# Kernel optimization log

Measured on AMD Instinct MI355X. Metric: run time of the kernel, lower is better.

Reference implementation:

```python
"""Hybrid autoregressive decoder trunk of DEPTH layers with parallel head groups (Hymba-style).

Each layer:
  adaLN: (shift, scale, gate) x 2 = silu(c) @ W_ada + b_ada          c: (BATCH, D_MODEL)
  mixer sub-layer: h = RMSNorm(x) * (1 + scale_a) + shift_a
    one combined input projection h @ W_in, columns partitioned into
      GLA group  : q, k, v, output gate, low-rank decay input  (4 heads, dk=64, dv=128)
      MLA group  : q latent, kv latent, shared rotary key        (4 heads, nope=128, rope=64, v=128)
    GLA: gated linear attention with data-dependent diagonal decay, chunked (chunk 64), head RMSNorm + swish gate
    MLA: low-rank q / kv compression with latent RMSNorm, decoupled rotary key shared over heads,
         per-head QK RMSNorm, causal softmax attention swept in 128-query blocks
    concat [GLA heads | MLA heads] -> one output projection; x += gate_a * out
  channel sub-layer: h = RMSNorm(x) * (1 + scale_f) + shift_f; x += gate_f * (relu(h W1)^2 W2)
Inputs: x (BATCH, SEQ, D_MODEL) f32, c (BATCH, D_MODEL) f32, positions (BATCH, SEQ) int32,
        per-layer weights stacked on a leading DEPTH axis.
Output: (BATCH, SEQ, D_MODEL).
"""
import jax, jax.numpy as jnp
from jax import lax

D_MODEL = 1024
BATCH = 4
SEQ = 8192
DEPTH = 2

GLA_HEADS = 4
GLA_DK = 64
GLA_DV = 128
GLA_GATE_RANK = 16
GLA_TAU = 16.0
GLA_CHUNK = 64
MLA_HEADS = 4
MLA_NOPE = 128
MLA_ROPE = 64
MLA_V = 128
MLA_Q_RANK = 256
MLA_KV_RANK = 128
ROPE_THETA = 10000.0
ATTN_BLOCK = 128
D_GLA = GLA_HEADS * GLA_DV
D_MLA = MLA_HEADS * MLA_V
D_MIX = D_GLA + D_MLA
D_FF = 4 * D_MODEL
N_MOD = 6
RMS_EPS = 1e-6
IN_SIZES = (GLA_HEADS * GLA_DK, GLA_HEADS * GLA_DK, D_GLA, D_GLA, GLA_GATE_RANK,
            MLA_Q_RANK, MLA_KV_RANK, MLA_ROPE)
D_IN = sum(IN_SIZES)


def split_cols(t, sizes):
    idx = []
    acc = 0
    for s in sizes[:-1]:
        acc += s
        idx.append(acc)
    return jnp.split(t, idx, axis=-1)


def rms_norm(x, gain=None):
    xf = x.astype(jnp.float32)
    y = xf * lax.rsqrt(jnp.mean(xf * xf, axis=-1, keepdims=True) + RMS_EPS)
    if gain is not None:
        y = y * gain.astype(jnp.float32)
    return y.astype(x.dtype)


def rope_tables(positions):
    inv_freq = ROPE_THETA ** (-jnp.arange(0, MLA_ROPE, 2, dtype=jnp.float32) / MLA_ROPE)
    ang = positions.astype(jnp.float32)[..., None] * inv_freq
    return jnp.cos(ang), jnp.sin(ang)


def apply_rope(t, cos, sin):
    t = t.astype(jnp.float32)
    half = t.shape[-1] // 2
    t1, t2 = t[..., :half], t[..., half:]
    return jnp.concatenate([t1 * cos - t2 * sin, t2 * cos + t1 * sin], axis=-1)


def gla_chunked(q, k, v, log_a):
    """Causal gated linear attention. q, k, log_a: (B, S, H, dk); v: (B, S, H, dv).
    S_t = diag(alpha_t) S_{t-1} + k_t^T v_t ;  o_t = q_t S_t   (evaluated chunkwise)."""
    B, S, H, dk = q.shape
    dv = v.shape[-1]
    C = GLA_CHUNK
    N = S // C

    def to_chunks(t):
        return t.reshape(B, N, C, H, t.shape[-1]).transpose(1, 0, 3, 2, 4)

    causal = jnp.tril(jnp.ones((C, C), dtype=bool))

    def step(state, inp):
        qc, kc, vc, gc = inp
        b = jnp.cumsum(gc, axis=2)
        o_inter = jnp.einsum('bhcd,bhde->bhce', qc * jnp.exp(b), state)
        diff = b[:, :, :, None, :] - b[:, :, None, :, :]
        decay = jnp.exp(jnp.where(causal[:, :, None], diff, -jnp.inf))
        attn = jnp.sum(qc[:, :, :, None, :] * kc[:, :, None, :, :] * decay, axis=-1)
        o_intra = jnp.einsum('bhij,bhje->bhie', attn, vc)
        b_last = b[:, :, -1:, :]
        k_dec = kc * jnp.exp(b_last - b)
        state = jnp.exp(b_last[:, :, 0, :])[..., None] * state + jnp.einsum('bhcd,bhce->bhde', k_dec, vc)
        return state, o_inter + o_intra

    state0 = jnp.zeros((B, H, dk, dv), dtype=jnp.float32)
    _, o = lax.scan(step, state0, (to_chunks(q), to_chunks(k), to_chunks(v), to_chunks(log_a)))
    return o.transpose(1, 0, 3, 2, 4).reshape(B, S, H, dv)


def mla_attention(q_nope, q_pe, k_nope, k_pe, v):
    """Causal softmax attention over 128-query blocks.
    q_nope (B,S,H,NOPE), q_pe (B,S,H,ROPE), k_nope (B,S,H,NOPE), k_pe (B,S,ROPE) shared, v (B,S,H,V)."""
    B, S, H, _ = q_nope.shape
    NB = S // ATTN_BLOCK
    scale = (MLA_NOPE + MLA_ROPE) ** -0.5
    key_idx = jnp.arange(S)

    def blocks(t):
        return t.reshape(B, NB, ATTN_BLOCK, *t.shape[2:]).swapaxes(0, 1)

    def one_block(args):
        qn, qp, blk = args
        s = (jnp.einsum('bqhd,bkhd->bhqk', qn, k_nope).astype(jnp.float32)
             + jnp.einsum('bqhr,bkr->bhqk', qp, k_pe).astype(jnp.float32)) * scale
        q_idx = blk * ATTN_BLOCK + jnp.arange(ATTN_BLOCK)
        mask = key_idx[None, :] <= q_idx[:, None]
        p = jax.nn.softmax(jnp.where(mask, s, -jnp.inf), axis=-1)
        return jnp.einsum('bhqk,bkhe->bqhe', p.astype(v.dtype), v)

    out = lax.map(one_block, (blocks(q_nope), blocks(q_pe), jnp.arange(NB)))
    return out.swapaxes(0, 1).reshape(B, S, H, v.shape[-1])


def hybrid_mixer(h, cos, sin, w_in, w_gate_up, b_gate, gla_out_norm, q_a_norm, w_q_up,
                 kv_a_norm, w_kv_up, q_norm_nope, k_norm_nope, q_norm_rope, k_norm_rope, w_out):
    B, S, _ = h.shape
    proj = h @ w_in
    g_q, g_k, g_v, g_o, g_a, m_q, m_kv, m_kpe = split_cols(proj, IN_SIZES)

    q = g_q.reshape(B, S, GLA_HEADS, GLA_DK).astype(jnp.float32) * (GLA_DK ** -0.5)
    k = g_k.reshape(B, S, GLA_HEADS, GLA_DK).astype(jnp.float32)
    v = g_v.reshape(B, S, GLA_HEADS, GLA_DV).astype(jnp.float32)
    log_a = jax.nn.log_sigmoid((g_a @ w_gate_up + b_gate).astype(jnp.float32)) / GLA_TAU
    log_a = log_a.reshape(B, S, GLA_HEADS, GLA_DK)
    o = gla_chunked(q, k, v, log_a)
    o = rms_norm(o, gla_out_norm) * jax.nn.silu(g_o.reshape(B, S, GLA_HEADS, GLA_DV).astype(jnp.float32))
    gla_out = o.reshape(B, S, D_GLA).astype(h.dtype)

    qh = (rms_norm(m_q, q_a_norm) @ w_q_up).reshape(B, S, MLA_HEADS, MLA_NOPE + MLA_ROPE)
    q_nope, q_pe = qh[..., :MLA_NOPE], qh[..., MLA_NOPE:]
    q_nope = rms_norm(q_nope, q_norm_nope)
    q_pe = apply_rope(rms_norm(q_pe, q_norm_rope), cos[:, :, None, :], sin[:, :, None, :])
    kv = (rms_norm(m_kv, kv_a_norm) @ w_kv_up).reshape(B, S, MLA_HEADS, MLA_NOPE + MLA_V)
    k_nope, mv = kv[..., :MLA_NOPE], kv[..., MLA_NOPE:]
    k_nope = rms_norm(k_nope, k_norm_nope)
    k_pe = apply_rope(rms_norm(m_kpe, k_norm_rope), cos, sin)
    mla_out = mla_attention(q_nope, q_pe, k_nope, k_pe, mv).reshape(B, S, D_MLA)

    mixed = jnp.concatenate([gla_out, mla_out.astype(gla_out.dtype)], axis=-1)
    return mixed @ w_out


def setup_inputs(seed: int = 0) -> dict:
    key = jax.random.key(seed)
    ks = jax.random.split(key, 24)
    f32 = jnp.float32

    def w(k, shape, fan_in):
        return jax.random.normal(k, shape, f32) * (fan_in ** -0.5)

    def gain(k, shape):
        return 1.0 + 0.02 * jax.random.normal(k, shape, f32)

    x = jax.random.normal(ks[0], (BATCH, SEQ, D_MODEL), f32)
    c = jax.random.normal(ks[1], (BATCH, D_MODEL), f32)
    offsets = jax.random.randint(ks[2], (BATCH, 1), 0, 1024, dtype=jnp.int32)
    positions = (offsets + jnp.arange(SEQ, dtype=jnp.int32)[None, :]).astype(jnp.int32)
    return {
        'x': x,
        'c': c,
        'positions': positions,
        'w_ada': w(ks[3], (DEPTH, D_MODEL, N_MOD * D_MODEL), D_MODEL),
        'b_ada': 0.02 * jax.random.normal(ks[4], (DEPTH, N_MOD * D_MODEL), f32),
        'w_in': w(ks[5], (DEPTH, D_MODEL, D_IN), D_MODEL),
        'w_gate_up': w(ks[6], (DEPTH, GLA_GATE_RANK, GLA_HEADS * GLA_DK), GLA_GATE_RANK),
        'b_gate': 0.1 * jax.random.normal(ks[7], (DEPTH, GLA_HEADS * GLA_DK), f32),
        'gla_out_norm': gain(ks[8], (DEPTH, GLA_DV)),
        'q_a_norm': gain(ks[9], (DEPTH, MLA_Q_RANK)),
        'w_q_up': w(ks[10], (DEPTH, MLA_Q_RANK, MLA_HEADS * (MLA_NOPE + MLA_ROPE)), MLA_Q_RANK),
        'kv_a_norm': gain(ks[11], (DEPTH, MLA_KV_RANK)),
        'w_kv_up': w(ks[12], (DEPTH, MLA_KV_RANK, MLA_HEADS * (MLA_NOPE + MLA_V)), MLA_KV_RANK),
        'q_norm_nope': gain(ks[13], (DEPTH, MLA_NOPE)),
        'k_norm_nope': gain(ks[14], (DEPTH, MLA_NOPE)),
        'q_norm_rope': gain(ks[15], (DEPTH, MLA_ROPE)),
        'k_norm_rope': gain(ks[16], (DEPTH, MLA_ROPE)),
        'w_out': w(ks[17], (DEPTH, D_MIX, D_MODEL), D_MIX),
        'w_mlp_up': w(ks[18], (DEPTH, D_MODEL, D_FF), D_MODEL),
        'w_mlp_down': w(ks[19], (DEPTH, D_FF, D_MODEL), D_FF),
    }


def reference(x, c, positions, w_ada, b_ada, w_in, w_gate_up, b_gate, gla_out_norm, q_a_norm,
              w_q_up, kv_a_norm, w_kv_up, q_norm_nope, k_norm_nope, q_norm_rope, k_norm_rope,
              w_out, w_mlp_up, w_mlp_down):
    cos, sin = rope_tables(positions)
    cond = jax.nn.silu(c)
    for l in range(DEPTH):
        mod = (cond @ w_ada[l] + b_ada[l])[:, None, :]
        shift_a, scale_a, gate_a, shift_f, scale_f, gate_f = jnp.split(mod, N_MOD, axis=-1)
        h = rms_norm(x) * (1.0 + scale_a) + shift_a
        mix = hybrid_mixer(h, cos, sin, w_in[l], w_gate_up[l], b_gate[l], gla_out_norm[l],
                           q_a_norm[l], w_q_up[l], kv_a_norm[l], w_kv_up[l], q_norm_nope[l],
                           k_norm_nope[l], q_norm_rope[l], k_norm_rope[l], w_out[l])
        x = x + gate_a * mix
        h = rms_norm(x) * (1.0 + scale_f) + shift_f
        x = x + gate_f * (jnp.square(jax.nn.relu(h @ w_mlp_up[l])) @ w_mlp_down[l])
    return x
```

## Files before the change

### kernel.hip

```cpp
#include <hip/hip_runtime.h>
#include <hip/hip_bf16.h>
#include <hip/hip_cooperative_groups.h>
#include <cstdio>
#include <cstdint>
#include <cmath>
namespace cg = cooperative_groups;
#define LAS __attribute__((address_space(3)))
__device__ __forceinline__ int opaque_tid() { int t = threadIdx.x; asm volatile("" : "+v"(t)); return t; }
__device__ __forceinline__ int opaque_int(int v) { asm volatile("" : "+s"(v)); return v; }
namespace pg8 {
#define PG8_LAS __attribute__((address_space(3)))
typedef unsigned short bf16_t;
typedef short bf16x8 __attribute__((ext_vector_type(8)));
typedef float f32x4 __attribute__((ext_vector_type(4)));
typedef unsigned u32x4 __attribute__((ext_vector_type(4)));
constexpr int BM = 256, BK = 64, HALF = 128, HTB = HALF * BK * 2  , STAGE_BYTES = 8 * HTB, NXCD = 8, WGM = 8;

__host__ __device__ __forceinline__ int lds_byte(int r, int c) { const int st = (r >> 4) * 2 + (c >> 5), rr = r & 15, cc = c & 31, ob = rr * 64 + cc * 2; return st * 1024 + (ob ^ (((ob >> 9) & 1) << 5)); }
__host__ __device__ __forceinline__ void stage_rc(int b, int& R, int& C) { const int st = b / 1024, sb = b % 1024, swz = sb ^ (((sb >> 9) & 1) << 5); R = (st >> 1) * 16 + swz / 64; C = (st & 1) * 32 + (swz % 64) / 2; }
__host__ __device__ __forceinline__ int perm32(int rho) { const int n = rho >> 4, i = rho & 15; return 8 * (i >> 2) + 4 * n + (i & 3); }

struct Unit { int pm, pn; };
struct Gemm { const bf16_t* A; const bf16_t* Bt; int M, N, K; };

// ... 12 lines not shown

__device__ __forceinline__ unsigned cvt_pk_bf16(float lo, float hi) { unsigned r; asm volatile("v_cvt_pk_bf16_f32 %0, %1, %2" : "=v"(r) : "v"(lo), "v"(hi)); return r; }
typedef float f32x2 __attribute__((ext_vector_type(2)));
__device__ __forceinline__ f32x2 gelu_pk(f32x2 v) {
    const f32x2 av = __builtin_elementwise_abs(v), d = av * 0.2316418882f + 1.0f;
    f32x2 t; t.x = __builtin_amdgcn_rcpf(d.x); t.y = __builtin_amdgcn_rcpf(d.y);
    f32x2 q = t * 0.5307027145f + (-0.7265760135f); q = q * t + 0.7107068705f; q = q * t + (-0.142248368f); q = q * t + 0.127414796f; q = q * t;
    const f32x2 s = (v * v) * (-0.72134752044f);
    f32x2 e; e.x = __builtin_amdgcn_exp2f(s.x); e.y = __builtin_amdgcn_exp2f(s.y);
    const f32x2 m = v * (q * e), r = v - m;
    f32x2 o; o.x = v.x < 0.f ? m.x : r.x; o.y = v.y < 0.f ? m.y : r.y; return o;
}

template <int ACT  > struct EpiBf16 {
    static constexpr bool PERM = true, AFTER_DRAIN = false; static_assert(ACT == 0 || ACT == 1 || ACT == 2, "EpiBf16: ACT is 0 (none), 1 (gelu_pk) or 2 (relu squared)");
    bf16_t* O; int ldc; const float* bias; int split_cols; size_t split_stride; float scale0;
    __device__ __forceinline__ void operator()(const f32x4 (&acc)[2][2][4][2], const Unit& u, int wr, int wc, int fr, int fq) const {
        const int row0 = u.pm * BM + wr * 64 + fr; int colt = u.pn * BM; bf16_t* base = O;
        float sc = 1.f; if (split_cols) { const int t = colt / split_cols; base += (size_t)t * split_stride; colt -= t * split_cols; if (t == 0) sc = scale0; }
        const int col0 = colt + wc * 32 + 8 * fq, bcol0 = u.pn * BM + wc * 32 + 8 * fq;
        f32x4 bv[2][2];
#pragma unroll
        for (int bj = 0; bj < 2; ++bj)
#pragma unroll
            for (int n = 0; n < 2; ++n) bv[bj][n] = bias ? *(const f32x4*)(bias + bcol0 + bj * HALF + 4 * n) : (f32x4){0.f, 0.f, 0.f, 0.f};
#pragma unroll
        for (int ai = 0; ai < 2; ++ai)
#pragma unroll
            for (int m = 0; m < 4; ++m) { bf16_t* rowp = base + (size_t)(row0 + ai * HALF + m * 16) * ldc + col0;
#pragma unroll
                for (int bj = 0; bj < 2; ++bj) { f32x4 v0 = acc[ai][bj][m][0] + bv[bj][0], v1 = acc[ai][bj][m][1] + bv[bj][1];
                    if (ACT == 1) { f32x2 a = gelu_pk((f32x2){v0[0], v0[1]}), b = gelu_pk((f32x2){v0[2], v0[3]}), c = gelu_pk((f32x2){v1[0], v1[1]}), d = gelu_pk((f32x2){v1[2], v1[3]});
                        v0 = (f32x4){a.x, a.y, b.x, b.y}; v1 = (f32x4){c.x, c.y, d.x, d.y}; }
                    if (ACT == 2) { v0 = __builtin_elementwise_max(v0, (f32x4){0.f, 0.f, 0.f, 0.f}); v1 = __builtin_elementwise_max(v1, (f32x4){0.f, 0.f, 0.f, 0.f}); v0 = v0 * v0; v1 = v1 * v1; }
                    v0 = v0 * sc; v1 = v1 * sc; u32x4 w; w.x = cvt_pk_bf16(v0[0], v0[1]); w.y = cvt_pk_bf16(v0[2], v0[3]); w.z = cvt_pk_bf16(v1[0], v1[1]); w.w = cvt_pk_bf16(v1[2], v1[3]);
                    *(u32x4*)(rowp + bj * HALF) = w; } }
    }
};
template <class Epi, class Sched, bool ALIGN_EPI = false, bool SP2 = false>
__device__ __forceinline__ void gemm_phase(PG8_LAS unsigned char* lds, const Gemm g, const Sched& S, const Epi& E) {
    const int tid = opaque_tid(), wid = __builtin_amdgcn_readfirstlane(tid >> 6), lane = tid & 63, wr = wid >> 2, wc = wid & 3, fr = lane & 15, fq = lane >> 4;
    const int K = g.K, nt = K / BK;
    unsigned voffA[2], voffB[2];
#pragma unroll
    for (int i = 0; i < 2; ++i) { int R, C; stage_rc(tid * 16 + i * 8192, R, C); const int Rb = Epi::PERM ? ((R & ~31) + perm32(R & 31)) : R;
        voffA[i] = (unsigned)(R * K + C) * 2u; voffB[i] = (unsigned)(Rb * K + C) * 2u; }
// ... 100 lines not shown
#undef PG8_SB
#undef PG8_STAGE
#undef PG8_LDA
#undef PG8_LDB
#undef PG8_MMA
#undef PG8_WAIT_V
#undef PG8_WAIT_L
#undef PG8_BAR
#undef PG8_SCHED
}
typedef unsigned u32x2 __attribute__((ext_vector_type(2)));
constexpr float RMS_EPS_F = 1e-6f;
struct EpiResGate {
    static constexpr bool PERM = false, AFTER_DRAIN = false;
    const float* xin; float* xout; const float* gate;
    __device__ __forceinline__ void operator()(const f32x4 (&acc)[2][2][4][2], const Unit& u, int wr, int wc, int fr, int fq) const {
        const int b = u.pm >> 5;
        const int col0 = u.pn * BM + wc * 32 + 4 * fq;
        const float* gp = gate + (size_t)b * 6144 + col0;
        f32x4 gv[2][2];
#pragma unroll
        for (int bj = 0; bj < 2; ++bj)
#pragma unroll
            for (int n = 0; n < 2; ++n) gv[bj][n] = *(const f32x4*)(gp + bj * HALF + n * 16);
#pragma unroll
        for (int ai = 0; ai < 2; ++ai)
#pragma unroll
            for (int m = 0; m < 4; ++m) { const size_t off = (size_t)(u.pm * BM + ai * HALF + wr * 64 + m * 16 + fr) * 1024 + col0;
#pragma unroll
                for (int bj = 0; bj < 2; ++bj)
#pragma unroll
                    for (int n = 0; n < 2; ++n) { const f32x4 xi = *(const f32x4*)(xin + off + bj * HALF + n * 16);
                        *(f32x4*)(xout + off + bj * HALF + n * 16) = xi + gv[bj][n] * acc[ai][bj][m][n]; } }
    }
};
struct EpiQN {
    static constexpr bool PERM = false, AFTER_DRAIN = false;
    bf16_t* Q; const float* gn_nope; PG8_LAS float* P;
    __device__ __forceinline__ void operator()(const f32x4 (&acc)[2][2][4][2], const Unit& u, int wr_, int wc_, int fr_, int fq_) const {
        int tx = threadIdx.x; asm volatile("" : "+v"(tx));
        const int fr = tx & 15, fq = (tx >> 4) & 3, wc = (tx >> 6) & 3, wr = tx >> 8;
        const int b = u.pm >> 5, s0 = (u.pm & 31) * BM;
#pragma unroll
            for (int ai = 0; ai < 2; ++ai)
#pragma unroll
                for (int m = 0; m < 4; ++m)
#pragma unroll
                    for (int bj = 0; bj < 2; ++bj) { float s = 0.f;
// ... 246 lines not shown
}
namespace mk {
typedef unsigned short bf16_t;
typedef short bf16x8 __attribute__((ext_vector_type(8)));
typedef float f32x4 __attribute__((ext_vector_type(4)));
typedef float f32x2 __attribute__((ext_vector_type(2)));
typedef float f32x16 __attribute__((ext_vector_type(16)));
typedef unsigned u32x2 __attribute__((ext_vector_type(2)));
typedef unsigned u32x4 __attribute__((ext_vector_type(4)));
constexpr int NB = 4, SEQ = 8192, T = NB * SEQ, DM = 1024, DEPTH = 2, DFF = 4096, NIN = 2048, NMOD = 6 * DM;
constexpr float EPS = 1e-6f;
constexpr size_t MiB = 1u << 20;
constexpr size_t W_IN = 0, W_Q = 4 * MiB, W_KV = W_Q + 384 * 1024, W_O = W_KV + 256 * 1024, W_1 = W_O + 2 * MiB, W_2 = W_1 + 8 * MiB, W_LAYER = 23 * MiB;
static_assert(W_2 + 8 * MiB <= W_LAYER, "weights");
constexpr size_t WS_W = 0, WS_MOD = 46 * MiB, WS_COS = 47 * MiB, WS_SIN = 51 * MiB, WS_HN = 55 * MiB, WS_QN = 119 * MiB, WS_KVN = 135 * MiB,
                 WS_GST = 143 * MiB, WS_GDV = 207 * MiB, WS_R = 208 * MiB, WS_BT = 464 * MiB, WS_END = 496 * MiB;
constexpr size_t WS_BAR = WS_MOD + 512 * 1024;
constexpr size_t R_PROJ = 0, R_Q = 128 * MiB, R_K = 176 * MiB, R_V = 224 * MiB;
constexpr int LDS_BYTES = 139264 + 64;
constexpr int MISC_OFF = 139264;
constexpr int EPI_OFF = 131072;

__device__ __forceinline__ float bf2f(unsigned short v) { return __uint_as_float((unsigned)v << 16); }
__device__ __forceinline__ unsigned f2bf(float f) { unsigned u = __float_as_uint(f); return (u + 0x7fffu + ((u >> 16) & 1u)) >> 16; }
__device__ __forceinline__ unsigned pk2(float lo, float hi) { return f2bf(lo) | (f2bf(hi) << 16); }
__device__ __forceinline__ float wave_sum(float v) {
#pragma unroll
    for (int o = 1; o < 64; o <<= 1) v += __shfl_xor(v, o);
    return v;
}
__device__ __forceinline__ float half_sum32(float v) {
// ... 27 lines not shown
    LAS float* sc = lds; LAS float* red = lds + 4096;
    for (int i = tid; i < 4096; i += 512) { const float v = c[i]; sc[i] = v / (1.0f + __expf(-v)); }
    __syncthreads();
    const float* wp = w_ada + (size_t)l * DM * NMOD + n0 + lane;
    float a0 = 0.f, a1 = 0.f, a2 = 0.f, a3 = 0.f;
#pragma unroll 8
    for (int k = wave * 128; k < wave * 128 + 128; ++k) { const float w = wp[(size_t)k * NMOD]; a0 += sc[k] * w; a1 += sc[1024 + k] * w; a2 += sc[2048 + k] * w; a3 += sc[3072 + k] * w; }
    red[(wave * 4 + 0) * 64 + lane] = a0; red[(wave * 4 + 1) * 64 + lane] = a1; red[(wave * 4 + 2) * 64 + lane] = a2; red[(wave * 4 + 3) * 64 + lane] = a3;
    __syncthreads();
    if (tid < 256) { const int b = tid >> 6; float s = b_ada[(size_t)l * NMOD + n0 + lane];
#pragma unroll
        for (int w = 0; w < 8; ++w) s += red[(w * 4 + b) * 64 + lane];
        mod[((size_t)l * 4 + b) * NMOD + n0 + lane] = s; }
    __syncthreads();
}
__device__ __forceinline__ void norm_rows(const float* xin, bf16_t* hn, const float* modl, int soff, int coff) {
    const int tid = opaque_tid(), lane = tid & 63, gw = blockIdx.x * 8 + (tid >> 6), NGW = gridDim.x * 8;
    for (int t = gw; t < T; t += NGW) {
        const f32x4* xr = (const f32x4*)(xin + (size_t)t * DM) + lane; f32x4 v[4]; float ss = 0.f;
#pragma unroll
        for (int j = 0; j < 4; ++j) { v[j] = xr[64 * j]; ss += (v[j][0] * v[j][0] + v[j][1] * v[j][1]) + (v[j][2] * v[j][2] + v[j][3] * v[j][3]); }
        const float rr = 1.0f / sqrtf(wave_sum(ss) * (1.0f / DM) + EPS);
        const float* mb = modl + (size_t)(t >> 13) * NMOD;
#pragma unroll
        for (int j = 0; j < 4; ++j) { const int col = 256 * j + 4 * lane;
            const f32x4 sc = *(const f32x4*)(mb + coff + col), sh = *(const f32x4*)(mb + soff + col);
            const f32x4 h = v[j] * rr * (sc + 1.0f) + sh;
            u32x2 w; w.x = pk2(h[0], h[1]); w.y = pk2(h[2], h[3]); *(u32x2*)(hn + (size_t)t * DM + col) = w; }
    }
}
__device__ __forceinline__ void prep_tokens(const bf16_t* proj, bf16_t* qn, bf16_t* kvn, bf16_t* Kb, const float* qa, const float* kva, const float* kr,
                                            const float* cosT, const float* sinT) {
    const int tid = opaque_tid(), lane = tid & 63, gw = blockIdx.x * 8 + (tid >> 6), NGW = gridDim.x * 8;
    for (int t = gw; t < T; t += NGW) {
        const bf16_t* pr = proj + (size_t)t * NIN;
        { const u32x2 w = *(const u32x2*)(pr + 1536 + 4 * lane);
          const float q0 = __uint_as_float(w.x << 16), q1 = __uint_as_float(w.x & 0xffff0000u), q2 = __uint_as_float(w.y << 16), q3 = __uint_as_float(w.y & 0xffff0000u);
          const float rr = 1.0f / sqrtf(wave_sum((q0 * q0 + q1 * q1) + (q2 * q2 + q3 * q3)) * (1.0f / 256.0f) + EPS);
          const f32x4 g = *(const f32x4*)(qa + 4 * lane);
          u32x2 o; o.x = pk2(q0 * rr * g[0], q1 * rr * g[1]); o.y = pk2(q2 * rr * g[2], q3 * rr * g[3]); *(u32x2*)(qn + (size_t)t * 256 + 4 * lane) = o; }
        { const unsigned w = *(const unsigned*)(pr + 1792 + 2 * lane);
          const float k0 = __uint_as_float(w << 16), k1 = __uint_as_float(w & 0xffff0000u);
          const float rr = 1.0f / sqrtf(wave_sum(k0 * k0 + k1 * k1) * (1.0f / 128.0f) + EPS);
// ... 19 lines not shown
        float bl;
        { float w[16];
#pragma unroll
          for (int q = 0; q < 16; ++q) w[q] = wgu[q * 256 + h * 64 + dk];
          const float bias = bg[h * 64 + dk];
          float loc[32]; float a = 0.f;
#pragma unroll
          for (int t0 = 0; t0 < 32; t0 += 8) { u32x4 g0[8], g1[8];
#pragma unroll
              for (int i = 0; i < 8; ++i) { const bf16_t* ga = proj + (row0 + 32 * hh + t0 + i) * NIN + 1984; g0[i] = *(const u32x4*)ga; g1[i] = *(const u32x4*)(ga + 8); }
#pragma unroll
              for (int i = 0; i < 8; ++i) { float x = bias;
#pragma unroll
                  for (int e2 = 0; e2 < 4; ++e2) { x += __uint_as_float(g0[i][e2] << 16) * w[2 * e2] + __uint_as_float(g0[i][e2] & 0xffff0000u) * w[2 * e2 + 1];
                                                   x += __uint_as_float(g1[i][e2] << 16) * w[8 + 2 * e2] + __uint_as_float(g1[i][e2] & 0xffff0000u) * w[8 + 2 * e2 + 1]; }
                  a += (fminf(x, 0.f) - log1pf(__expf(-fabsf(x)))) * (1.0f / 16.0f);
                  loc[t0 + i] = a; } }
          const float tot0 = __shfl(a, r);
          const float off = hh ? tot0 : 0.f;
#pragma unroll
          for (int t = 0; t < 32; ++t) { const float v = loc[t] + off; Bw[(32 * hh + t) * 33 + r] = v; Btab[(row0 + 32 * hh + t) * 256 + h * 64 + dk] = v; }
          asm volatile("s_waitcnt lgkmcnt(0)" ::: "memory");
          bl = Bw[63 * 33 + r]; }
        f32x16 acc[4] = {};
#pragma unroll
        for (int ks = 0; ks < 4; ++ks) { bf16x8 bv;
#pragma unroll
            for (int j = 0; j < 8; ++j) { const int t = 16 * ks + 8 * hh + j;
                bv[j] = (short)f2bf(bf2f(proj[(row0 + t) * NIN + 256 + h * 64 + dk]) * __expf(bl - Bw[t * 33 + r])); }
#pragma unroll
            for (int dvb = 0; dvb < 4; ++dvb) { bf16x8 av;
// ... 49 lines not shown
                u32x4 w; w.x = pk2(__uint_as_float(kw[0] << 16) * __expf(-b0[0]), __uint_as_float(kw[0] & 0xffff0000u) * __expf(-b0[1]));
                         w.y = pk2(__uint_as_float(kw[1] << 16) * __expf(-b0[2]), __uint_as_float(kw[1] & 0xffff0000u) * __expf(-b0[3]));
                         w.z = pk2(__uint_as_float(kw[2] << 16) * __expf(-b1[0]), __uint_as_float(kw[2] & 0xffff0000u) * __expf(-b1[1]));
                         w.w = pk2(__uint_as_float(kw[3] << 16) * __expf(-b1[2]), __uint_as_float(kw[3] & 0xffff0000u) * __expf(-b1[3]));
                x = __builtin_amdgcn_mfma_f32_32x32x16_bf16(__builtin_bit_cast(bf16x8, w), qe[ks], x, 0, 0, 0); }
            if (sb == tb) {
#pragma unroll
                for (int i = 0; i < 16; ++i) if (crow(i, hh) > r) x[i] = 0.f; }
#pragma unroll
            for (int s2 = 0; s2 < 2; ++s2) { u32x4 xw; xw.x = pk2(x[8 * s2], x[8 * s2 + 1]); xw.y = pk2(x[8 * s2 + 2], x[8 * s2 + 3]); xw.z = pk2(x[8 * s2 + 4], x[8 * s2 + 5]); xw.w = pk2(x[8 * s2 + 6], x[8 * s2 + 7]);
#pragma unroll
                for (int dvb = 0; dvb < 4; ++dvb) { bf16x8 vb;
#pragma unroll
                    for (int j = 0; j < 8; ++j) { const int sk = 32 * sb + 16 * s2 + 8 * (j >> 2) + 4 * hh + (j & 3); vb[j] = (short)proj[(row0 + sk) * NIN + 512 + h * 128 + 32 * dvb + r]; }
                    o[dvb] = __builtin_amdgcn_mfma_f32_32x32x16_bf16(__builtin_bit_cast(bf16x8, xw), vb, o[dvb], 0, 0, 0); } } }
#pragma unroll
        for (int i = 0; i < 16; ++i) { const int t = 32 * tb + crow(i, hh);
            const float tot = half_sum32((o[0][i] * o[0][i] + o[1][i] * o[1][i]) + (o[2][i] * o[2][i] + o[3][i] * o[3][i]));
            const float rr = 1.0f / sqrtf(tot * (1.0f / 128.0f) + EPS);
#pragma unroll
            for (int dvb = 0; dvb < 4; ++dvb) { const float g = bf2f(proj[(row0 + t) * NIN + 1024 + h * 128 + 32 * dvb + r]);
                const float val = o[dvb][i] * rr * gout[32 * dvb + r] * (g / (1.0f + __expf(-g)));
                mixed[(row0 + t) * DM + h * 128 + 32 * dvb + r] = (bf16_t)f2bf(val); } }
    }
}
}
#define XB_TMO      128
#define XB_XCNT(j)  (256  + 64 * (j))
#define XB_XSUB(j)  (1280 + 64 * (j))
#define XB_XGEN(j)  (2304 + 64 * (j))
#define XB_TOP      3328
#define XB_TOPGEN   3392
#define XCD_BAR_WORDS 3456
#define XB_SPIN_CAP (1u << 18)

__device__ __forceinline__ unsigned xb_ld(unsigned* p)              { return __hip_atomic_load(p, __ATOMIC_RELAXED, __HIP_MEMORY_SCOPE_AGENT); }
__device__ __forceinline__ unsigned xb_add(unsigned* p, unsigned v) { return __hip_atomic_fetch_add(p, v, __ATOMIC_RELAXED, __HIP_MEMORY_SCOPE_AGENT); }
// ... 78 lines not shown
    extern __shared__ __attribute__((aligned(16))) unsigned char lds[];
    cg::grid_group grid = cg::this_grid();
    const int tid = opaque_tid(), lane = tid & 63, wave = __builtin_amdgcn_readfirstlane(tid >> 6);
    const int G = gridDim.x;
    PG8_LAS unsigned char* ldsl = (PG8_LAS unsigned char*)lds;
    LAS float* ldsf = (LAS float*)lds;
    unsigned char* ws = a.ws;
    const float* x_in = a.in[0]; const float* c_in = a.in[1]; const int* pos = (const int*)a.in[2];
    const float* w_ada = a.in[3]; const float* b_ada = a.in[4];
    float* mod = (float*)(ws + WS_MOD); float* cosT = (float*)(ws + WS_COS); float* sinT = (float*)(ws + WS_SIN);
    bf16_t* HN = (bf16_t*)(ws + WS_HN); bf16_t* QN = (bf16_t*)(ws + WS_QN); bf16_t* KVN = (bf16_t*)(ws + WS_KVN);
    float* GST = (float*)(ws + WS_GST); float* GDV = (float*)(ws + WS_GDV); float* BT = (float*)(ws + WS_BT);
    bf16_t* PROJ = (bf16_t*)(ws + WS_R + R_PROJ); bf16_t* QB_ = (bf16_t*)(ws + WS_R + R_Q); bf16_t* KB_ = (bf16_t*)(ws + WS_R + R_K); bf16_t* VB_ = (bf16_t*)(ws + WS_R + R_V);
    bf16_t* HB = (bf16_t*)(ws + WS_R);
    float* xout = a.out;
#if USE_XB
    volatile LAS unsigned* MISC = (volatile LAS unsigned*)(ldsl + MISC_OFF);
    if (tid < 16) MISC[tid] = 0u;
    __syncthreads();
    const XcdBarrier xbar = xcd_barrier_post((unsigned*)(ws + WS_BAR), MISC);
#endif

#if (PHM >> 0) & 1
    for (int u = blockIdx.x; u < 192; u += G) adaln_unit(u, c_in, w_ada, b_ada, mod, ldsf);
    __syncthreads();
    { const int gt = blockIdx.x * 512 + tid, GT = G * 512;
      for (int e = gt; e < T * 32; e += GT) { const int t = e >> 5, j = e & 31;
          const float ang = (float)pos[t] * a.inv_freq[j];
          const double turns = (double)ang * 0.15915494309189535; const float fr = (float)(turns - rint(turns)) * 6.283185307179586f;
          cosT[e] = cosf(fr); sinT[e] = sinf(fr); } }
    { LAS float* scr = (LAS float*)(ldsl + wave * 16384);
      const int gw = blockIdx.x * 8 + wave, NGW = G * 8;
      constexpr int I_IN = 16 * 64, I_Q = 4 * 24, I_KV = 2 * 32, I_O = 16 * 32, I_1 = 16 * 128, I_2 = 64 * 32, I_L = I_IN + I_Q + I_KV + I_O + I_1 + I_2;
      for (int it = gw; it < DEPTH * I_L; it += NGW) { const int l = it / I_L; int r = it % I_L; unsigned char* wl = ws + WS_W + (size_t)l * W_LAYER;
          if (r < I_IN) { transpose_item(a.in[5] + (size_t)l * 1024 * 2000, 1024, 2000, 2048, (bf16_t*)(wl + W_IN), 1, scr, r, lane); continue; } r -= I_IN;
          if (r < I_Q) { transpose_item(a.in[10] + (size_t)l * 256 * 768, 256, 768, 768, (bf16_t*)(wl + W_Q), 2, scr, r, lane); continue; } r -= I_Q;
          if (r < I_KV) { transpose_item(a.in[12] + (size_t)l * 128 * 1024, 128, 1024, 1024, (bf16_t*)(wl + W_KV), 0, scr, r, lane); continue; } r -= I_KV;
          if (r < I_O) { transpose_item(a.in[17] + (size_t)l * 1024 * 1024, 1024, 1024, 1024, (bf16_t*)(wl + W_O), 0, scr, r, lane); continue; } r -= I_O;
          if (r < I_1) { transpose_item(a.in[18] + (size_t)l * 1024 * 4096, 1024, 4096, 4096, (bf16_t*)(wl + W_1), 0, scr, r, lane); continue; } r -= I_1;
          transpose_item(a.in[19] + (size_t)l * 4096 * 1024, 4096, 1024, 1024, (bf16_t*)(wl + W_2), 0, scr, r, lane); } }
#endif
    grid.sync();
#if (PHM >> 1) & 1
    norm_rows(x_in, HN, mod, 0, 1024);
#endif
    GSYNC();

#pragma unroll 1
    for (int l = 0; l < DEPTH; ++l) {
        const float* modl = mod + (size_t)l * 4 * NMOD;
        unsigned char* wl = ws + WS_W + (size_t)l * W_LAYER;
        const float* xin = l == 0 ? x_in : xout;
#if (PHM >> 2) & 1
        REPEAT(2) { pg8::Gemm g{HN, (const bf16_t*)(wl + W_IN), T, NIN, DM}; pg8::StaticOrder S; S.init(T, NIN, G, (int)blockIdx.x);
          pg8::EpiBf16<0> E{PROJ, NIN, nullptr, 0, 0, 1.f};
          pg8::gemm_phase<pg8::EpiBf16<0>, pg8::StaticOrder, true, true>(ldsl, g, S, E); }
#endif
        GSYNC();
#if (PHM >> 3) & 1
        REPEAT(3) prep_tokens(PROJ, QN, KVN, KB_, a.in[9] + l * 256, a.in[11] + l * 128, a.in[16] + l * 64, cosT, sinT);
#endif
#if (PHM >> 4) & 1
        REPEAT(4) gla_pass_a(ldsf, PROJ, a.in[6] + (size_t)l * 16 * 256, a.in[7] + l * 256, BT, GST, GDV);
#endif
        GSYNC();
#if (PHM >> 5) & 1
        REPEAT(5) { int kq = 256; asm volatile("" : "+s"(kq));
          pg8::Gemm g{QN, (const bf16_t*)(wl + W_Q), T, 512, kq}; pg8::StaticOrder S; S.init(T, 512, G, (int)blockIdx.x);
          pg8::EpiQN E{QB_, a.in[13] + l * 128, (PG8_LAS float*)(ldsl + EPI_OFF)};
          pg8::gemm_phase<pg8::EpiQN, pg8::StaticOrder, true, true>(ldsl, g, S, E); }
// ... 12 lines not shown
#endif
#if (PHM >> 7) & 1
        gla_scan(GST, GDV);
#endif
        GSYNC();
#if (PHM >> 8) & 1
        REPEAT(8) att::attn_phase((char*)lds, (const att::bf16*)QB_, (const att::bf16*)KB_, (const att::bf16*)VB_, (att::bf16*)HN);
#endif
        __syncthreads();
#if (PHM >> 9) & 1
        REPEAT(9) gla_pass_c(PROJ, BT, GST, a.in[8] + l * 128, HN);
#endif
        GSYNC();
#if (PHM >> 10) & 1
        { pg8::Gemm g{HN, (const bf16_t*)(wl + W_O), T, DM, DM}; pg8::StaticOrder S; S.init(T, DM, G, (int)blockIdx.x);
          pg8::EpiResGate E{xin, xout, modl + 2048};
          pg8::gemm_phase<pg8::EpiResGate, pg8::StaticOrder, true, true>(ldsl, g, S, E); }
#endif
        GSYNC();
        REPEAT(14) norm_rows(xout, HN, modl, 3072, 4096);
        GSYNC();
#if (PHM >> 11) & 1
        REPEAT(11) { pg8::Gemm g{HN, (const bf16_t*)(wl + W_1), T, DFF, DM}; pg8::StaticOrder S; S.init(T, DFF, G, (int)blockIdx.x);
          pg8::EpiBf16<2> E{HB, DFF, nullptr, 0, 0, 1.f};
          pg8::gemm_phase<pg8::EpiBf16<2>, pg8::StaticOrder, true, true>(ldsl, g, S, E); }
#endif
        GSYNC();
#if (PHM >> 12) & 1
        { pg8::Gemm g{HB, (const bf16_t*)(wl + W_2), T, DM, DFF}; pg8::StaticOrder S; S.init(T, DM, G, (int)blockIdx.x);
          pg8::EpiResGate E{xout, xout, modl + 5120};
          pg8::gemm_phase<pg8::EpiResGate, pg8::StaticOrder, true, true>(ldsl, g, S, E); }
#endif
        if (l + 1 < DEPTH) {
            GSYNC();
            norm_rows(xout, HN, mod + (size_t)(l + 1) * 4 * NMOD, 0, 1024);
            GSYNC();
        }
    }
}

extern "C" void kernel_launch(void* const* d_in, const int* in_sizes, int n_in, void* d_out, int out_size, void* d_ws, size_t ws_size, hipStream_t stream) {
    static int grid = 0;
    if (grid == 0) {
        if (n_in != 20 || out_size != mk::T * mk::DM || ws_size < mk::WS_END) { fprintf(stderr, "kernel_launch: unexpected shapes (n_in %d out %d ws %zu)\n", n_in, out_size, ws_size); grid = -1; return; }
        int dev = 0, cus = 0, per = 0;
        (void)hipGetDevice(&dev); (void)hipDeviceGetAttribute(&cus, hipDeviceAttributeMultiprocessorCount, dev);
        (void)hipFuncSetAttribute((const void*)mega_fwd, hipFuncAttributeMaxDynamicSharedMemorySize, mk::LDS_BYTES);
        if (hipOccupancyMaxActiveBlocksPerMultiprocessor(&per, (const void*)mega_fwd, 512, mk::LDS_BYTES) != hipSuccess || per < 1) per = 1;
        (void)hipGetLastError();
        grid = cus * per; if (grid > 256) grid = 256;
    }
    if (grid < 0) return;
// ... 10 lines not shown
```

Measured before the change: 3.227 ms.

## Fold adaLN RMSNorm into residual-GEMM epilogues via row sum-of-squares and shift bias

The residual-gate GEMM epilogue now also emits the next sub-layer's scaled bf16 activation, x*(1+scale). It accumulates per-row sums of squares with atomics, which removes the separate norm_rows passes and two grid syncs per layer. The following GEMM epilogue applies the rsqrt row scale and adds a precomputed per-batch bias (shift @ W) built once by bias_rows. Minor math tweaks also land: fast log/rcp/rsq and hoisted gout loads in the GLA code. The cost is atomic traffic, an extra epilogue store, and a bias precompute phase, plus a numerical change because normalisation is applied after the matmul.

New measurement: 3.156 ms. 2.2% less time.

```diff
diff --git a/kernel.hip b/kernel.hip
--- a/kernel.hip
+++ b/kernel.hip
@@ -50,11 +50,12 @@
 
 template <int ACT  > struct EpiBf16 {
     static constexpr bool PERM = true, AFTER_DRAIN = false; static_assert(ACT == 0 || ACT == 1 || ACT == 2, "EpiBf16: ACT is 0 (none), 1 (gelu_pk) or 2 (relu squared)");
-    bf16_t* O; int ldc; const float* bias; int split_cols; size_t split_stride; float scale0;
+    bf16_t* O; int ldc; const float* bias; int split_cols; size_t split_stride; float scale0; const float* rowss = nullptr; int bstride = 0;
     __device__ __forceinline__ void operator()(const f32x4 (&acc)[2][2][4][2], const Unit& u, int wr, int wc, int fr, int fq) const {
         const int row0 = u.pm * BM + wr * 64 + fr; int colt = u.pn * BM; bf16_t* base = O;
         float sc = 1.f; if (split_cols) { const int t = colt / split_cols; base += (size_t)t * split_stride; colt -= t * split_cols; if (t == 0) sc = scale0; }
         const int col0 = colt + wc * 32 + 8 * fq, bcol0 = u.pn * BM + wc * 32 + 8 * fq;
+        const float* bias = this->bias ? this->bias + (size_t)(u.pm >> 5) * bstride : nullptr;
         f32x4 bv[2][2];
 #pragma unroll
         for (int bj = 0; bj < 2; ++bj)
@@ -64,8 +65,9 @@
         for (int ai = 0; ai < 2; ++ai)
 #pragma unroll
             for (int m = 0; m < 4; ++m) { bf16_t* rowp = base + (size_t)(row0 + ai * HALF + m * 16) * ldc + col0;
-#pragma unroll
-                for (int bj = 0; bj < 2; ++bj) { f32x4 v0 = acc[ai][bj][m][0] + bv[bj][0], v1 = acc[ai][bj][m][1] + bv[bj][1];
+                const float rs = rowss ? __builtin_amdgcn_rsqf(rowss[row0 + ai * HALF + m * 16] * (1.0f / 1024.0f) + 1e-6f) : 1.0f;
+#pragma unroll
+                for (int bj = 0; bj < 2; ++bj) { f32x4 v0 = acc[ai][bj][m][0] * rs + bv[bj][0], v1 = acc[ai][bj][m][1] * rs + bv[bj][1];
                     if (ACT == 1) { f32x2 a = gelu_pk((f32x2){v0[0], v0[1]}), b = gelu_pk((f32x2){v0[2], v0[3]}), c = gelu_pk((f32x2){v1[0], v1[1]}), d = gelu_pk((f32x2){v1[2], v1[3]});
                         v0 = (f32x4){a.x, a.y, b.x, b.y}; v1 = (f32x4){c.x, c.y, d.x, d.y}; }
                     if (ACT == 2) { v0 = __builtin_elementwise_max(v0, (f32x4){0.f, 0.f, 0.f, 0.f}); v1 = __builtin_elementwise_max(v1, (f32x4){0.f, 0.f, 0.f, 0.f}); v0 = v0 * v0; v1 = v1 * v1; }
@@ -196,24 +198,35 @@
 struct EpiResGate {
     static constexpr bool PERM = false, AFTER_DRAIN = false;
     const float* xin; float* xout; const float* gate;
-    __device__ __forceinline__ void operator()(const f32x4 (&acc)[2][2][4][2], const Unit& u, int wr, int wc, int fr, int fq) const {
+    bf16_t* anext; const float* scale_next; float* rss_next;
+    __device__ __forceinline__ void operator()(const f32x4 (&acc)[2][2][4][2], const Unit& u, int wr_, int wc_, int fr_, int fq_) const {
+        int tx = threadIdx.x; asm volatile("" : "+v"(tx));
+        const int fr = tx & 15, fq = (tx >> 4) & 3, wc = (tx >> 6) & 3, wr = tx >> 8;
         const int b = u.pm >> 5;
         const int col0 = u.pn * BM + wc * 32 + 4 * fq;
         const float* gp = gate + (size_t)b * 6144 + col0;
-        f32x4 gv[2][2];
+        f32x4 gv[2][2], sv[2][2];
 #pragma unroll
         for (int bj = 0; bj < 2; ++bj)
 #pragma unroll
-            for (int n = 0; n < 2; ++n) gv[bj][n] = *(const f32x4*)(gp + bj * HALF + n * 16);
+            for (int n = 0; n < 2; ++n) { gv[bj][n] = *(const f32x4*)(gp + bj * HALF + n * 16);
+                sv[bj][n] = anext ? *(const f32x4*)(scale_next + (size_t)b * 6144 + col0 + bj * HALF + n * 16) + 1.0f : (f32x4){0.f, 0.f, 0.f, 0.f}; }
 #pragma unroll
         for (int ai = 0; ai < 2; ++ai)
 #pragma unroll
-            for (int m = 0; m < 4; ++m) { const size_t off = (size_t)(u.pm * BM + ai * HALF + wr * 64 + m * 16 + fr) * 1024 + col0;
+            for (int m = 0; m < 4; ++m) { int row = u.pm * BM + ai * HALF + wr * 64 + m * 16 + fr; asm volatile("" : "+v"(row));
+                const size_t off = (size_t)row * 1024 + col0; float ss = 0.f;
 #pragma unroll
                 for (int bj = 0; bj < 2; ++bj)
 #pragma unroll
                     for (int n = 0; n < 2; ++n) { const f32x4 xi = *(const f32x4*)(xin + off + bj * HALF + n * 16);
-                        *(f32x4*)(xout + off + bj * HALF + n * 16) = xi + gv[bj][n] * acc[ai][bj][m][n]; } }
+                        const f32x4 xn = xi + gv[bj][n] * acc[ai][bj][m][n];
+                        *(f32x4*)(xout + off + bj * HALF + n * 16) = xn;
+                        if (anext) { ss += (xn[0] * xn[0] + xn[1] * xn[1]) + (xn[2] * xn[2] + xn[3] * xn[3]);
+                            const f32x4 an = xn * sv[bj][n]; u32x2 w; w.x = cvt_pk_bf16(an[0], an[1]); w.y = cvt_pk_bf16(an[2], an[3]);
+                            *(u32x2*)(anext + off + bj * HALF + n * 16) = w; } }
+                if (anext) { ss += __shfl_xor(ss, 16); ss += __shfl_xor(ss, 32); if (fq == 0) atomicAdd(rss_next + row, ss); }
+                asm volatile("" ::: "memory"); }
     }
 };
 struct EpiQN {
@@ -490,7 +503,7 @@
 constexpr size_t W_IN = 0, W_Q = 4 * MiB, W_KV = W_Q + 384 * 1024, W_O = W_KV + 256 * 1024, W_1 = W_O + 2 * MiB, W_2 = W_1 + 8 * MiB, W_LAYER = 23 * MiB;
 static_assert(W_2 + 8 * MiB <= W_LAYER, "weights");
 constexpr size_t WS_W = 0, WS_MOD = 46 * MiB, WS_COS = 47 * MiB, WS_SIN = 51 * MiB, WS_HN = 55 * MiB, WS_QN = 119 * MiB, WS_KVN = 135 * MiB,
-                 WS_GST = 143 * MiB, WS_GDV = 207 * MiB, WS_R = 208 * MiB, WS_BT = 464 * MiB, WS_END = 496 * MiB;
+                 WS_GST = 143 * MiB, WS_GDV = 207 * MiB, WS_R = 208 * MiB, WS_BT = 464 * MiB, WS_RSS = 496 * MiB, WS_BIAS = 497 * MiB, WS_END = 498 * MiB;
 constexpr size_t WS_BAR = WS_MOD + 512 * 1024;
 constexpr size_t R_PROJ = 0, R_Q = 128 * MiB, R_K = 176 * MiB, R_V = 224 * MiB;
 constexpr int LDS_BYTES = 139264 + 64;
@@ -548,19 +561,34 @@
         mod[((size_t)l * 4 + b) * NMOD + n0 + lane] = s; }
     __syncthreads();
 }
-__device__ __forceinline__ void norm_rows(const float* xin, bf16_t* hn, const float* modl, int soff, int coff) {
+__device__ __forceinline__ void prenorm_rows(const float* xin, bf16_t* an, float* rss, const float* modl, int coff) {
     const int tid = opaque_tid(), lane = tid & 63, gw = blockIdx.x * 8 + (tid >> 6), NGW = gridDim.x * 8;
     for (int t = gw; t < T; t += NGW) {
         const f32x4* xr = (const f32x4*)(xin + (size_t)t * DM) + lane; f32x4 v[4]; float ss = 0.f;
 #pragma unroll
         for (int j = 0; j < 4; ++j) { v[j] = xr[64 * j]; ss += (v[j][0] * v[j][0] + v[j][1] * v[j][1]) + (v[j][2] * v[j][2] + v[j][3] * v[j][3]); }
-        const float rr = 1.0f / sqrtf(wave_sum(ss) * (1.0f / DM) + EPS);
+        ss = wave_sum(ss); if (lane == 0) rss[t] = ss;
         const float* mb = modl + (size_t)(t >> 13) * NMOD;
 #pragma unroll
         for (int j = 0; j < 4; ++j) { const int col = 256 * j + 4 * lane;
-            const f32x4 sc = *(const f32x4*)(mb + coff + col), sh = *(const f32x4*)(mb + soff + col);
-            const f32x4 h = v[j] * rr * (sc + 1.0f) + sh;
-            u32x2 w; w.x = pk2(h[0], h[1]); w.y = pk2(h[2], h[3]); *(u32x2*)(hn + (size_t)t * DM + col) = w; }
+            const f32x4 sc = *(const f32x4*)(mb + coff + col);
+            const f32x4 h = v[j] * (sc + 1.0f);
+            u32x2 w; w.x = pk2(h[0], h[1]); w.y = pk2(h[2], h[3]); *(u32x2*)(an + (size_t)t * DM + col) = w; }
+    }
+}
+__device__ __forceinline__ void bias_rows(const bf16_t* Wt, int N, const float* modl, int soff, float* bias) {
+    const int tid = opaque_tid(), lane = tid & 63, gw = blockIdx.x * 8 + (tid >> 6), NGW = gridDim.x * 8;
+    for (int n = gw; n < N; n += NGW) {
+        const u32x4 w0 = *(const u32x4*)(Wt + (size_t)n * 1024 + 16 * lane), w1 = *(const u32x4*)(Wt + (size_t)n * 1024 + 16 * lane + 8);
+        float wf[16];
+#pragma unroll
+        for (int e2 = 0; e2 < 4; ++e2) { wf[2 * e2] = __uint_as_float(w0[e2] << 16); wf[2 * e2 + 1] = __uint_as_float(w0[e2] & 0xffff0000u);
+                                         wf[8 + 2 * e2] = __uint_as_float(w1[e2] << 16); wf[8 + 2 * e2 + 1] = __uint_as_float(w1[e2] & 0xffff0000u); }
+#pragma unroll
+        for (int b = 0; b < 4; ++b) { const float* sp = modl + (size_t)b * NMOD + soff + 16 * lane; float s = 0.f;
+#pragma unroll
+            for (int q = 0; q < 4; ++q) { const f32x4 sv = *(const f32x4*)(sp + 4 * q); s += (sv[0] * wf[4 * q] + sv[1] * wf[4 * q + 1]) + (sv[2] * wf[4 * q + 2] + sv[3] * wf[4 * q + 3]); }
+            s = wave_sum(s); if (lane == 0) bias[(size_t)b * N + n] = s; }
     }
 }
 __device__ __forceinline__ void prep_tokens(const bf16_t* proj, bf16_t* qn, bf16_t* kvn, bf16_t* Kb, const float* qa, const float* kva, const float* kr,
@@ -610,7 +638,7 @@
 #pragma unroll
                   for (int e2 = 0; e2 < 4; ++e2) { x += __uint_as_float(g0[i][e2] << 16) * w[2 * e2] + __uint_as_float(g0[i][e2] & 0xffff0000u) * w[2 * e2 + 1];
                                                    x += __uint_as_float(g1[i][e2] << 16) * w[8 + 2 * e2] + __uint_as_float(g1[i][e2] & 0xffff0000u) * w[8 + 2 * e2 + 1]; }
-                  a += (fminf(x, 0.f) - log1pf(__expf(-fabsf(x)))) * (1.0f / 16.0f);
+                  a += (fminf(x, 0.f) - __logf(1.0f + __expf(-fabsf(x)))) * (1.0f / 16.0f);
                   loc[t0 + i] = a; } }
           const float tot0 = __shfl(a, r);
           const float off = hh ? tot0 : 0.f;
@@ -690,13 +718,16 @@
 #pragma unroll
                     for (int j = 0; j < 8; ++j) { const int sk = 32 * sb + 16 * s2 + 8 * (j >> 2) + 4 * hh + (j & 3); vb[j] = (short)proj[(row0 + sk) * NIN + 512 + h * 128 + 32 * dvb + r]; }
                     o[dvb] = __builtin_amdgcn_mfma_f32_32x32x16_bf16(__builtin_bit_cast(bf16x8, xw), vb, o[dvb], 0, 0, 0); } } }
+        float gn[4];
+#pragma unroll
+        for (int dvb = 0; dvb < 4; ++dvb) gn[dvb] = gout[32 * dvb + r];
 #pragma unroll
         for (int i = 0; i < 16; ++i) { const int t = 32 * tb + crow(i, hh);
             const float tot = half_sum32((o[0][i] * o[0][i] + o[1][i] * o[1][i]) + (o[2][i] * o[2][i] + o[3][i] * o[3][i]));
-            const float rr = 1.0f / sqrtf(tot * (1.0f / 128.0f) + EPS);
+            const float rr = __builtin_amdgcn_rsqf(tot * (1.0f / 128.0f) + EPS);
 #pragma unroll
             for (int dvb = 0; dvb < 4; ++dvb) { const float g = bf2f(proj[(row0 + t) * NIN + 1024 + h * 128 + 32 * dvb + r]);
-                const float val = o[dvb][i] * rr * gout[32 * dvb + r] * (g / (1.0f + __expf(-g)));
+                const float val = o[dvb][i] * rr * gn[dvb] * (g * __builtin_amdgcn_rcpf(1.0f + __expf(-g)));
                 mixed[(row0 + t) * DM + h * 128 + 32 * dvb + r] = (bf16_t)f2bf(val); } }
     }
 }
@@ -805,6 +836,7 @@
     bf16_t* PROJ = (bf16_t*)(ws + WS_R + R_PROJ); bf16_t* QB_ = (bf16_t*)(ws + WS_R + R_Q); bf16_t* KB_ = (bf16_t*)(ws + WS_R + R_K); bf16_t* VB_ = (bf16_t*)(ws + WS_R + R_V);
     bf16_t* HB = (bf16_t*)(ws + WS_R);
     float* xout = a.out;
+    float* RSS = (float*)(ws + WS_RSS); float* BIAS = (float*)(ws + WS_BIAS); bf16_t* AN1 = (bf16_t*)(ws + WS_GST);
 #if USE_XB
     volatile LAS unsigned* MISC = (volatile LAS unsigned*)(ldsl + MISC_OFF);
     if (tid < 16) MISC[tid] = 0u;
@@ -820,6 +852,7 @@
           const float ang = (float)pos[t] * a.inv_freq[j];
           const double turns = (double)ang * 0.15915494309189535; const float fr = (float)(turns - rint(turns)) * 6.283185307179586f;
           cosT[e] = cosf(fr); sinT[e] = sinf(fr); } }
+    { float* rz = (float*)(ws + WS_RSS) + T; const int gt = blockIdx.x * 512 + tid, GT = G * 512; for (int e = gt; e < 3 * T; e += GT) rz[e] = 0.f; }
     { LAS float* scr = (LAS float*)(ldsl + wave * 16384);
       const int gw = blockIdx.x * 8 + wave, NGW = G * 8;
       constexpr int I_IN = 16 * 64, I_Q = 4 * 24, I_KV = 2 * 32, I_O = 16 * 32, I_1 = 16 * 128, I_2 = 64 * 32, I_L = I_IN + I_Q + I_KV + I_O + I_1 + I_2;
@@ -832,9 +865,10 @@
           transpose_item(a.in[19] + (size_t)l * 4096 * 1024, 4096, 1024, 1024, (bf16_t*)(wl + W_2), 0, scr, r, lane); } }
 #endif
     grid.sync();
-#if (PHM >> 1) & 1
-    norm_rows(x_in, HN, mod, 0, 1024);
-#endif
+    prenorm_rows(x_in, HN, RSS, mod, 1024);
+    for (int l = 0; l < DEPTH; ++l) { unsigned char* wl = ws + WS_W + (size_t)l * W_LAYER; const float* modl = mod + (size_t)l * 4 * NMOD;
+        bias_rows((const bf16_t*)(wl + W_IN), NIN, modl, 0, BIAS + (size_t)l * 4 * NIN);
+        bias_rows((const bf16_t*)(wl + W_1), DFF, modl, 3072, BIAS + 2 * 4 * NIN + (size_t)l * 4 * DFF); }
     GSYNC();
 
 #pragma unroll 1
@@ -844,7 +878,7 @@
         const float* xin = l == 0 ? x_in : xout;
 #if (PHM >> 2) & 1
         REPEAT(2) { pg8::Gemm g{HN, (const bf16_t*)(wl + W_IN), T, NIN, DM}; pg8::StaticOrder S; S.init(T, NIN, G, (int)blockIdx.x);
-          pg8::EpiBf16<0> E{PROJ, NIN, nullptr, 0, 0, 1.f};
+          pg8::EpiBf16<0> E{PROJ, NIN, BIAS + (size_t)l * 4 * NIN, 0, 0, 1.f, RSS + (size_t)(2 * l) * T, NIN};
           pg8::gemm_phase<pg8::EpiBf16<0>, pg8::StaticOrder, true, true>(ldsl, g, S, E); }
 #endif
         GSYNC();
@@ -887,28 +921,23 @@
         GSYNC();
 #if (PHM >> 10) & 1
         { pg8::Gemm g{HN, (const bf16_t*)(wl + W_O), T, DM, DM}; pg8::StaticOrder S; S.init(T, DM, G, (int)blockIdx.x);
-          pg8::EpiResGate E{xin, xout, modl + 2048};
+          pg8::EpiResGate E{xin, xout, modl + 2048, AN1, modl + 4096, RSS + (size_t)(2 * l + 1) * T};
           pg8::gemm_phase<pg8::EpiResGate, pg8::StaticOrder, true, true>(ldsl, g, S, E); }
 #endif
-        GSYNC();
-        REPEAT(14) norm_rows(xout, HN, modl, 3072, 4096);
         GSYNC();
 #if (PHM >> 11) & 1
-        REPEAT(11) { pg8::Gemm g{HN, (const bf16_t*)(wl + W_1), T, DFF, DM}; pg8::StaticOrder S; S.init(T, DFF, G, (int)blockIdx.x);
-          pg8::EpiBf16<2> E{HB, DFF, nullptr, 0, 0, 1.f};
+        REPEAT(11) { pg8::Gemm g{AN1, (const bf16_t*)(wl + W_1), T, DFF, DM}; pg8::StaticOrder S; S.init(T, DFF, G, (int)blockIdx.x);
+          pg8::EpiBf16<2> E{HB, DFF, BIAS + 2 * 4 * NIN + (size_t)l * 4 * DFF, 0, 0, 1.f, RSS + (size_t)(2 * l + 1) * T, DFF};
           pg8::gemm_phase<pg8::EpiBf16<2>, pg8::StaticOrder, true, true>(ldsl, g, S, E); }
 #endif
         GSYNC();
 #if (PHM >> 12) & 1
         { pg8::Gemm g{HB, (const bf16_t*)(wl + W_2), T, DM, DFF}; pg8::StaticOrder S; S.init(T, DM, G, (int)blockIdx.x);
-          pg8::EpiResGate E{xout, xout, modl + 5120};
+          const bool more = l + 1 < DEPTH;
+          pg8::EpiResGate E{xout, xout, modl + 5120, more ? HN : nullptr, mod + (size_t)(l + 1) * 4 * NMOD + 1024, RSS + (size_t)(2 * l + 2) * T};
           pg8::gemm_phase<pg8::EpiResGate, pg8::StaticOrder, true, true>(ldsl, g, S, E); }
 #endif
-        if (l + 1 < DEPTH) {
-            GSYNC();
-            norm_rows(xout, HN, mod + (size_t)(l + 1) * 4 * NMOD, 0, 1024);
-            GSYNC();
-        }
+        if (l + 1 < DEPTH) GSYNC();
     }
 }
 
```
